# Kernel tuning notes

Measured on AMD Instinct MI355X. Metric: run time of the kernel, lower is better.

The kernel has to match this reference:

```python
"""Hybrid bidirectional encoder trunk (2 layers) applied to two request groups with shared weights.

Each layer:
  x += W_out [ RetentionGroup(n) ++ GQAGroup(n) ],  n = RMSNorm(x), one combined input projection
  x += MemoryCrossAttention(RMSNorm(x), RMSNorm(mem))          (4 heads, 256 memory tokens)
  x += W_down( GELU(a) * u ),  [a|u] = DWConv3(RMSNorm(x) W_up)  (centred depthwise conv over positions)
final RMSNorm.

Inputs:  x_prompt (BATCH, SEQ, D_MODEL), x_sample (DEC_BATCH, DEC_SEQ, D_MODEL),
         mem_prompt (BATCH, 256, D_MODEL), mem_sample (DEC_BATCH, 256, D_MODEL), weights stacked over DEPTH.
Outputs: (y_prompt (BATCH, SEQ, D_MODEL), y_sample (DEC_BATCH, DEC_SEQ, D_MODEL)).
"""
import jax, jax.numpy as jnp
from jax import lax

D_MODEL = 4096
BATCH = 4
SEQ = 2048
DEPTH = 2
DEC_BATCH = 1
DEC_SEQ = 8192

HEAD_DIM = 128
RET_HEADS = 16
ATT_Q_HEADS = 16
ATT_KV_HEADS = 4
GQA_GROUP = ATT_Q_HEADS // ATT_KV_HEADS
RET_W = RET_HEADS * HEAD_DIM
ATT_Q_W = ATT_Q_HEADS * HEAD_DIM
ATT_KV_W = ATT_KV_HEADS * HEAD_DIM
MIX_W = RET_W + ATT_Q_W
IN_PROJ_W = 4 * RET_W + ATT_Q_W + 2 * ATT_KV_W
SPLITS = (RET_W, 2 * RET_W, 3 * RET_W, 4 * RET_W, 4 * RET_W + ATT_Q_W, 4 * RET_W + ATT_Q_W + ATT_KV_W)
RET_CHUNK = 128
Q_BLOCK = 128
GRID_W = 64
ROPE_THETA = 10000.0
MEM_TOKENS = 256
MEM_HEADS = 4
MEM_HEAD_DIM = 128
MEM_W = MEM_HEADS * MEM_HEAD_DIM
D_FF = 11008
CONV_W = 3
EPS = 1e-6


F32 = jnp.float32


def rms_norm(x, g):
    xf = x.astype(F32)
    y = xf * lax.rsqrt(jnp.mean(xf * xf, axis=-1, keepdims=True) + EPS)
    return (y * g.astype(F32)).astype(x.dtype)


def axial_rope_tables(seq_len):
    rows = seq_len // GRID_W
    r, c = jnp.meshgrid(jnp.arange(rows), jnp.arange(GRID_W), indexing="ij")
    r = r.reshape(-1).astype(F32)
    c = c.reshape(-1).astype(F32)
    half = HEAD_DIM // 2
    freqs = ROPE_THETA ** (-jnp.arange(0, half, 2, dtype=F32) / half)
    ang_r = r[:, None] * freqs
    ang_c = c[:, None] * freqs
    return (jnp.cos(ang_r), jnp.sin(ang_r), jnp.cos(ang_c), jnp.sin(ang_c))


def _rotate(x, cos, sin):
    x1, x2 = jnp.split(x, 2, axis=-1)
    cos = cos[:, None, :]
    sin = sin[:, None, :]
    return jnp.concatenate([x1 * cos - x2 * sin, x2 * cos + x1 * sin], axis=-1)


def apply_axial_rope(x, tables):
    cos_r, sin_r, cos_c, sin_c = tables
    xf = x.astype(F32)
    half = HEAD_DIM // 2
    out = jnp.concatenate([_rotate(xf[..., :half], cos_r, sin_r),
                           _rotate(xf[..., half:], cos_c, sin_c)], axis=-1)
    return out.astype(x.dtype)


def retention_one_direction(q, k, v, log_g, strict):
    """Chunkwise-recurrent retention, forward in position order.
    q, k: (B, H, S, dk) f32; v: (B, H, S, dv) f32; log_g: (H,) log decay (<0).
    out[n] = sum_{m<=n (m<n if strict)} gamma^(n-m) (q_n . k_m) v_m
    """
    B, H, S, dk = q.shape
    dv = v.shape[-1]
    nc = S // RET_CHUNK
    qc = q.reshape(B, H, nc, RET_CHUNK, dk)
    kc = k.reshape(B, H, nc, RET_CHUNK, dk)
    vc = v.reshape(B, H, nc, RET_CHUNK, dv)
    idx = jnp.arange(RET_CHUNK, dtype=F32)
    diff = idx[:, None] - idx[None, :]
    mask = (diff > 0) if strict else (diff >= 0)
    decay = jnp.where(mask, jnp.exp(jnp.maximum(diff, 0.0) * log_g[:, None, None]), 0.0)
    scores = jnp.einsum("bhncd,bhnmd->bhncm", qc, kc) * decay[None, :, None]
    intra = jnp.einsum("bhncm,bhnme->bhnce", scores, vc)
    zeta = jnp.exp((RET_CHUNK - 1 - idx)[None, :] * log_g[:, None])
    kv = jnp.einsum("bhnmd,hm,bhnme->nbhde", kc, zeta, vc)
    chunk_decay = jnp.exp(RET_CHUNK * log_g)[None, :, None, None]

    def step(state, kv_n):
        return chunk_decay * state + kv_n, state

    _, prev = lax.scan(step, jnp.zeros((B, H, dk, dv), F32), kv)
    xi = jnp.exp((idx + 1)[None, :] * log_g[:, None])
    inter = jnp.einsum("bhncd,hc,nbhde->bhnce", qc, xi, prev)
    return (intra + inter).reshape(B, H, S, dv)


def bidirectional_retention(q, k, v, g, log_g):
    """q, k, v, g: (B, S, H, dh); log_g: (2, H) forward/backward log decays. Returns (B, S, H*dh)."""
    B, S, H, dh = v.shape
    qf = q.astype(F32).transpose(0, 2, 1, 3)
    kf = (k.astype(F32) * HEAD_DIM ** -0.5).transpose(0, 2, 1, 3)
    vf = v.astype(F32).transpose(0, 2, 1, 3)
    fw = retention_one_direction(qf, kf, vf, log_g[0], False)
    bw = retention_one_direction(qf[:, :, ::-1], kf[:, :, ::-1], vf[:, :, ::-1], log_g[1], True)[:, :, ::-1]
    y = fw + bw
    y = y * lax.rsqrt(jnp.mean(y * y, axis=-1, keepdims=True) + EPS)
    y = y.transpose(0, 2, 1, 3)
    out = jax.nn.silu(g.astype(F32)) * y
    return out.reshape(B, S, H * dh).astype(v.dtype)


def blocked_gqa(q, k, v):
    """Bidirectional grouped-query attention swept in Q_BLOCK-query blocks.
    q: (B, S, HQ, dh); k, v: (B, S, HKV, dh). Returns (B, S, HQ*dh)."""
    B, S, _, dh = q.shape
    nb = S // Q_BLOCK
    qb = q.reshape(B, nb, Q_BLOCK, ATT_KV_HEADS, GQA_GROUP, dh).transpose(1, 0, 3, 4, 2, 5)
    scale = dh ** -0.5

    def one_block(qi):
        s = jnp.einsum("bkgqd,bskd->bkgqs", qi, k, preferred_element_type=F32) * scale
        p = jax.nn.softmax(s, axis=-1)
        return jnp.einsum("bkgqs,bskd->bkgqd", p.astype(v.dtype), v)

    o = lax.map(one_block, qb)
    return o.transpose(1, 0, 4, 2, 3, 5).reshape(B, S, ATT_Q_HEADS * dh)


def memory_cross_attention(xn, memn, w_cq, w_ckv, w_co):
    B, S, _ = xn.shape
    M = memn.shape[1]
    q = (xn @ w_cq).reshape(B, S, MEM_HEADS, MEM_HEAD_DIM)
    kv = (memn @ w_ckv).reshape(B, M, 2, MEM_HEADS, MEM_HEAD_DIM)
    k, v = kv[:, :, 0], kv[:, :, 1]
    s = jnp.einsum("bshd,bmhd->bhsm", q, k, preferred_element_type=F32) * MEM_HEAD_DIM ** -0.5
    p = jax.nn.softmax(s, axis=-1)
    o = jnp.einsum("bhsm,bmhd->bshd", p.astype(v.dtype), v).reshape(B, S, MEM_W)
    return o @ w_co


def conv_gated_ffn(xn, w_up, conv_w, conv_b, w_down):
    h = xn @ w_up
    hp = jnp.pad(h, ((0, 0), (1, 1), (0, 0)))
    c = hp[:, :-2] * conv_w[0] + hp[:, 1:-1] * conv_w[1] + hp[:, 2:] * conv_w[2] + conv_b
    a, u = jnp.split(c, 2, axis=-1)
    return (jax.nn.gelu(a, approximate=False) * u) @ w_down


def encoder_trunk(x, mem, w_in, w_out, ret_decay_logit, q_norm, k_norm, norm_mix, norm_cross,
                  norm_mem, w_cq, w_ckv, w_co, norm_ffn, w_up, conv_w, conv_b, w_down, norm_final):
    B, S, _ = x.shape
    rope = axial_rope_tables(S)
    for l in range(DEPTH):
        n = rms_norm(x, norm_mix[l])
        proj = n @ w_in[l]
        rq, rk, rv, rg, aq, ak, av = jnp.split(proj, SPLITS, axis=-1)
        rq = apply_axial_rope(rq.reshape(B, S, RET_HEADS, HEAD_DIM), rope)
        rk = apply_axial_rope(rk.reshape(B, S, RET_HEADS, HEAD_DIM), rope)
        rv = rv.reshape(B, S, RET_HEADS, HEAD_DIM)
        rg = rg.reshape(B, S, RET_HEADS, HEAD_DIM)
        log_g = jax.nn.log_sigmoid(ret_decay_logit[l].astype(F32))
        ret_out = bidirectional_retention(rq, rk, rv, rg, log_g)
        aq = rms_norm(aq.reshape(B, S, ATT_Q_HEADS, HEAD_DIM), q_norm[l])
        ak = rms_norm(ak.reshape(B, S, ATT_KV_HEADS, HEAD_DIM), k_norm[l])
        aq = apply_axial_rope(aq, rope)
        ak = apply_axial_rope(ak, rope)
        av = av.reshape(B, S, ATT_KV_HEADS, HEAD_DIM)
        att_out = blocked_gqa(aq, ak, av)
        x = x + jnp.concatenate([ret_out, att_out], axis=-1) @ w_out[l]
        memn = rms_norm(mem, norm_mem[l])
        x = x + memory_cross_attention(rms_norm(x, norm_cross[l]), memn, w_cq[l], w_ckv[l], w_co[l])
        x = x + conv_gated_ffn(rms_norm(x, norm_ffn[l]), w_up[l], conv_w[l], conv_b[l], w_down[l])
    return rms_norm(x, norm_final)


def setup_inputs(seed: int = 0) -> dict:
    key = jax.random.key(seed)
    ks = jax.random.split(key, 24)
    nrm = jax.random.normal
    h = jnp.arange(RET_HEADS, dtype=F32)
    base_logit = jnp.log(2.0 ** (5.0 + h) - 1.0)
    return {
        "x_prompt": nrm(ks[0], (BATCH, SEQ, D_MODEL), F32),
        "x_sample": nrm(ks[1], (DEC_BATCH, DEC_SEQ, D_MODEL), F32),
        "mem_prompt": nrm(ks[2], (BATCH, MEM_TOKENS, D_MODEL), F32),
        "mem_sample": nrm(ks[3], (DEC_BATCH, MEM_TOKENS, D_MODEL), F32),
        "w_in": nrm(ks[4], (DEPTH, D_MODEL, IN_PROJ_W), F32) * D_MODEL ** -0.5,
        "w_out": nrm(ks[5], (DEPTH, MIX_W, D_MODEL), F32) * MIX_W ** -0.5,
        "ret_decay_logit": base_logit[None, None, :] + 0.05 * nrm(ks[6], (DEPTH, 2, RET_HEADS), F32),
        "q_norm": 1.0 + 0.02 * nrm(ks[7], (DEPTH, HEAD_DIM), F32),
        "k_norm": 1.0 + 0.02 * nrm(ks[8], (DEPTH, HEAD_DIM), F32),
        "norm_mix": 1.0 + 0.02 * nrm(ks[9], (DEPTH, D_MODEL), F32),
        "norm_cross": 1.0 + 0.02 * nrm(ks[10], (DEPTH, D_MODEL), F32),
        "norm_mem": 1.0 + 0.02 * nrm(ks[11], (DEPTH, D_MODEL), F32),
        "w_cq": nrm(ks[12], (DEPTH, D_MODEL, MEM_W), F32) * D_MODEL ** -0.5,
        "w_ckv": nrm(ks[13], (DEPTH, D_MODEL, 2 * MEM_W), F32) * D_MODEL ** -0.5,
        "w_co": nrm(ks[14], (DEPTH, MEM_W, D_MODEL), F32) * MEM_W ** -0.5,
        "norm_ffn": 1.0 + 0.02 * nrm(ks[15], (DEPTH, D_MODEL), F32),
        "w_up": nrm(ks[16], (DEPTH, D_MODEL, 2 * D_FF), F32) * D_MODEL ** -0.5,
        "conv_w": nrm(ks[17], (DEPTH, CONV_W, 2 * D_FF), F32) * CONV_W ** -0.5,
        "conv_b": 0.02 * nrm(ks[18], (DEPTH, 2 * D_FF), F32),
        "w_down": nrm(ks[19], (DEPTH, D_FF, D_MODEL), F32) * D_FF ** -0.5,
        "norm_final": 1.0 + 0.02 * nrm(ks[20], (D_MODEL,), F32),
    }


def reference(x_prompt, x_sample, mem_prompt, mem_sample, w_in, w_out, ret_decay_logit, q_norm, k_norm,
              norm_mix, norm_cross, norm_mem, w_cq, w_ckv, w_co, norm_ffn, w_up, conv_w, conv_b, w_down,
              norm_final):
    y_prompt = encoder_trunk(x_prompt, mem_prompt, w_in, w_out, ret_decay_logit, q_norm, k_norm, norm_mix,
                             norm_cross, norm_mem, w_cq, w_ckv, w_co, norm_ffn, w_up, conv_w, conv_b, w_down,
                             norm_final)
    y_sample = encoder_trunk(x_sample, mem_sample, w_in, w_out, ret_decay_logit, q_norm, k_norm, norm_mix,
                             norm_cross, norm_mem, w_cq, w_ckv, w_co, norm_ffn, w_up, conv_w, conv_b, w_down,
                             norm_final)
    return (y_prompt, y_sample)
```

## Files before the change

### kernel.hip

```cpp
#include <hip/hip_runtime.h>
#include <cstdio>
#include <cstdint>

#define GAS __attribute__((address_space(1)))
#define LAS __attribute__((address_space(3)))
typedef unsigned short bf16_t;
typedef short bf16x8 __attribute__((ext_vector_type(8)));
typedef short s16x4 __attribute__((ext_vector_type(4)));
typedef float f32x4 __attribute__((ext_vector_type(4)));
typedef float f32x2 __attribute__((ext_vector_type(2)));
typedef float f32x16 __attribute__((ext_vector_type(16)));
typedef unsigned u32x4 __attribute__((ext_vector_type(4)));
typedef unsigned u32x2 __attribute__((ext_vector_type(2)));

constexpr int DM = 4096, MROWS = 16384, NIN = 11264, DFF = 11008, NUP = 22016, MEMROWS = 1280, MEMW = 512;
constexpr float EPS = 1e-6f;
#ifndef MK_N_LAUNCHES
#define MK_N_LAUNCHES 1
#endif

__device__ __forceinline__ unsigned cvt_pk_bf16(float lo, float hi) { unsigned r; asm volatile("v_cvt_pk_bf16_f32 %0, %1, %2" : "=v"(r) : "v"(lo), "v"(hi)); return r; }
__device__ __forceinline__ float bf_lo(unsigned w) { return __uint_as_float(w << 16); }
__device__ __forceinline__ float bf_hi(unsigned w) { return __uint_as_float(w & 0xffff0000u); }
__device__ __forceinline__ float bf2f(bf16_t b) { return __uint_as_float(((unsigned)b) << 16); }
// ... 5 lines not shown

__host__ __device__ __forceinline__ int lds_byte(int r, int c) { const int st = (r >> 4) * 2 + (c >> 5), rr = r & 15, cc = c & 31, ob = rr * 64 + cc * 2; return st * 1024 + (ob ^ (((ob >> 9) & 1) << 5)); }
__host__ __device__ __forceinline__ void stage_rc(int b, int& R, int& C) { const int st = b / 1024, sb = b % 1024, swz = sb ^ (((sb >> 9) & 1) << 5); R = (st >> 1) * 16 + swz / 64; C = (st & 1) * 32 + (swz % 64) / 2; }
__host__ __device__ __forceinline__ int perm32(int rho) { const int n = rho >> 4, i = rho & 15; return 8 * (i >> 2) + 4 * n + (i & 3); }

struct Unit { int pm, pn, kt0, nkt, fin; };
struct Gemm { const bf16_t* A; const bf16_t* Bt; int M, N, K; };

struct StaticOrder {
    int nM, nN, nwg, G, c, pn_inner;
    __host__ __device__ void init(int M, int N, int G_, int c_, int pn_inner_ = 0) { nM = M / BM; nN = N / BM; nwg = nM * nN; G = G_; c = c_; pn_inner = pn_inner_; }
    __host__ __device__ bool next(int i, Unit& u) const { return map((long)i * G + c, u); }
    __host__ __device__ bool map(long L, Unit& u) const {
        if (L >= nwg) return false;
        int wgid = (int)L; { const int q = nwg / NXCD, r = nwg % NXCD, xcd = wgid % NXCD, off = wgid / NXCD; wgid = (xcd < r ? xcd * (q + 1) : r * (q + 1) + (xcd - r) * q) + off; }
        const int nig = WGM * nN, gid = wgid / nig, fm = gid * WGM, gsz = (nM - fm) < WGM ? (nM - fm) : WGM;
        if (pn_inner) { u.pm = fm + ((wgid % nig) / nN); u.pn = (wgid % nig) % nN; } else { u.pm = fm + ((wgid % nig) % gsz); u.pn = (wgid % nig) / gsz; }
        u.kt0 = 0; u.nkt = 0; u.fin = 1; return true;
    }
    __device__ __forceinline__ void a_ready(const Unit&) const {}
    __device__ __forceinline__ void done(const Unit&) const {}
};

struct SplitLastOrder : StaticOrder {
    int full, ntl;
    __device__ bool next(int i, Unit& u) const {
        if (i < full) return StaticOrder::next(i, u);
        if (i > full) return false;
        const int half = G / 2, cc = c < half ? c : c - half;
        if (!map((long)full * G + cc, u)) return false;
        u.nkt = ntl / 2; u.kt0 = c < half ? 0 : ntl / 2; u.fin = c < half ? 2 : 3; return true;
    }
};

#define SPLITK_HANDOFF() \
    if (u.fin == 3) { \
            f32x4* dst = (f32x4*)scr + ((size_t)slot * 32) * 512 + (((wr * 4 + wc) * 4 + fq) * 16 + fr); \
_Pragma("unroll") \
            for (int ai = 0; ai < 2; ++ai) \
_Pragma("unroll") \
                for (int bj = 0; bj < 2; ++bj) \
_Pragma("unroll") \
                    for (int m = 0; m < 4; ++m) \
_Pragma("unroll") \
                        for (int n = 0; n < 2; ++n) { const int k = ((ai * 2 + bj) * 4 + m) * 2 + n; f32x4* p = dst + (size_t)k * 512; \
                            asm volatile("global_store_dwordx4 %0, %1, off sc1" :: "v"(p), "v"(acc[ai][bj][m][n]) : "memory"); } \
// ... 389 lines not shown
#undef PG8_SB
#undef PG8_STAGE
#undef PG8_STAGEB
#undef PG8_LDA
#undef PG8_LDB
#undef PG8_MMA
#undef PG8_WAIT_V
#undef PG8_WAIT_L
#undef PG8_BAR
#undef PG8_SCHED
}
}

namespace att {
constexpr int D = 128, NW = 8, QBLK = 32, KVBLK = 64;
constexpr float SCALE = 0.088388347648318440f;
constexpr float THR = 8.f;
constexpr int SHM_V = KVBLK * D * 2, SHM_K = KVBLK * D * 2, SHM_ATTN = 2 * SHM_V + 2 * SHM_K + NW * 64 * 4;
#define KSWZ(row, colB) ((row) * 256 + ((colB) ^ (((row) & 7) << 4)))
#define SBAR() __builtin_amdgcn_sched_barrier(0)
__device__ __forceinline__ int crow(int r, int hi) { return (r & 3) + 8 * (r >> 2) + 4 * hi; }
__device__ __forceinline__ unsigned cvtpk(float lo, float hi) { unsigned r; asm volatile("v_cvt_pk_bf16_f32 %0, %1, %2" : "=v"(r) : "v"(lo), "v"(hi)); return r; }

template <bool FIXM> __device__ __forceinline__ void partialSM(f32x16& p0, f32x16& p1, float& m_reg, float& mn, float& alpha, float mshC) {
  constexpr float C = SCALE * 1.4426950408889634f;
  if constexpr (FIXM) {
    alpha = 1.f; mn = 0.f;
#pragma unroll
    for (int r = 0; r < 16; ++r) p0[r] = __builtin_amdgcn_exp2f(p0[r]);
    return;
  }
  float pmax = p0[0];
#pragma unroll
  for (int r = 1; r < 16; ++r) pmax = fmaxf(pmax, p0[r]);
#pragma unroll
  for (int r = 0; r < 16; ++r) pmax = fmaxf(pmax, p1[r]);
  { auto rr = __builtin_amdgcn_permlane32_swap(__float_as_uint(pmax), __float_as_uint(pmax), false, false);
    pmax = fmaxf(__uint_as_float(rr[0]), __uint_as_float(rr[1])); }
  if (__builtin_expect(__all(pmax - m_reg <= THR / SCALE), 1)) { mn = m_reg; alpha = 1.f; }
  else { mn = fmaxf(m_reg, pmax); alpha = __builtin_amdgcn_exp2f((m_reg - mn) * C); m_reg = mn; }
  float mnC = -mn * C;
#pragma unroll
  for (int r = 0; r < 16; ++r) p0[r] = fmaf(p0[r], C, mnC);
#pragma unroll
  for (int r = 0; r < 16; ++r) p1[r] = fmaf(p1[r], C, mnC);
#pragma unroll
  for (int r = 0; r < 16; ++r) p0[r] = __builtin_amdgcn_exp2f(p0[r]);
}
__device__ __forceinline__ void finishSM(f32x16& p0, f32x16& p1, float alpha, float& l_reg, bf16x8& pa0, bf16x8& pa1, bf16x8& pa2, bf16x8& pa3) {
#pragma unroll
// ... 3 lines not shown
  for (int r = 0; r < 16; ++r) ps += p0[r];
#pragma unroll
  for (int r = 0; r < 16; ++r) ps += p1[r];
  { auto rr = __builtin_amdgcn_permlane32_swap(__float_as_uint(ps), __float_as_uint(ps), false, false);
    ps = __uint_as_float(rr[0]) + __uint_as_float(rr[1]); }
  l_reg = l_reg * alpha + ps;
#define PK4(P, BASE, OUT) do { unsigned a0 = cvtpk(P[BASE + 0], P[BASE + 1]), a1 = cvtpk(P[BASE + 2], P[BASE + 3]);   \
    unsigned b0 = cvtpk(P[BASE + 4], P[BASE + 5]), b1 = cvtpk(P[BASE + 6], P[BASE + 7]);                              \
    auto r0 = __builtin_amdgcn_permlane32_swap(a0, b0, false, false); auto r1 = __builtin_amdgcn_permlane32_swap(a1, b1, false, false); \
    u32x4 w = {r0[0], r1[0], r0[1], r1[1]}; OUT = *reinterpret_cast<bf16x8*>(&w); } while (0)
  PK4(p0, 0, pa0); PK4(p0, 8, pa1); PK4(p1, 0, pa2); PK4(p1, 8, pa3);
#undef PK4
}
__device__ __forceinline__ void qkt(f32x16& p0, f32x16& p1, const LAS unsigned char* Ks, const bf16x8* qr, int r32, int hi, float init = 0.f) {
#pragma unroll
  for (int r = 0; r < 16; ++r) { p0[r] = init; p1[r] = init; }
#pragma unroll
  for (int d0 = 0; d0 < 8; ++d0) { int cb = (d0 * 16 + hi * 8) * 2;
    bf16x8 b0 = *reinterpret_cast<const LAS bf16x8*>(Ks + KSWZ(r32, cb));
    bf16x8 b1 = *reinterpret_cast<const LAS bf16x8*>(Ks + KSWZ(32 + r32, cb));
    p0 = __builtin_amdgcn_mfma_f32_32x32x16_bf16(b0, qr[d0], p0, 0, 0, 0);
    p1 = __builtin_amdgcn_mfma_f32_32x32x16_bf16(b1, qr[d0], p1, 0, 0, 0); }
}
__device__ __forceinline__ int v_st(int k, int c) { const int kk = (k & ~0xC) | ((k & 4) << 1) | ((k & 8) >> 1); return ((kk >> 3) * 4 + (c >> 5)) * 512 + ((kk & 7) * 32 + (c & 31)) * 2; }
__device__ __forceinline__ int v_rd_base(int lane) { return ((lane & 3) << 3) | (((lane >> 2) & 3) << 6) | (((lane >> 4) & 1) << 5) | (((lane >> 5) & 1) << 8); }
constexpr int v_rd_off(int d0, int ks, int half) { return d0 * 512 + ks * 4096 + half * 2048; }
template <int OFF> __device__ __forceinline__ s16x4 tr_read(int vb) {
  s16x4 r; asm volatile("ds_read_b64_tr_b16 %0, %1 offset:%2" : "=&v"(r) : "v"(vb), "i"(OFF) : "memory"); return r;
}
template <int D0> __device__ __forceinline__ void pv_one(f32x16& od, int vb, bf16x8 pa0, bf16x8 pa1, bf16x8 pa2, bf16x8 pa3) {
  const s16x4 l0 = tr_read<v_rd_off(D0, 0, 0)>(vb), h0 = tr_read<v_rd_off(D0, 0, 1)>(vb), l1 = tr_read<v_rd_off(D0, 1, 0)>(vb), h1 = tr_read<v_rd_off(D0, 1, 1)>(vb);
  const s16x4 l2 = tr_read<v_rd_off(D0, 2, 0)>(vb), h2 = tr_read<v_rd_off(D0, 2, 1)>(vb), l3 = tr_read<v_rd_off(D0, 3, 0)>(vb), h3 = tr_read<v_rd_off(D0, 3, 1)>(vb);
  asm volatile("s_waitcnt lgkmcnt(0)" ::: "memory"); SBAR();
#define PK(L, H) (bf16x8){L[0], L[1], L[2], L[3], H[0], H[1], H[2], H[3]}
  od = __builtin_amdgcn_mfma_f32_32x32x16_bf16(pa0, PK(l0, h0), od, 0, 0, 0);
  od = __builtin_amdgcn_mfma_f32_32x32x16_bf16(pa1, PK(l1, h1), od, 0, 0, 0);
  od = __builtin_amdgcn_mfma_f32_32x32x16_bf16(pa2, PK(l2, h2), od, 0, 0, 0);
  od = __builtin_amdgcn_mfma_f32_32x32x16_bf16(pa3, PK(l3, h3), od, 0, 0, 0);
#undef PK
}
__device__ __forceinline__ void pv_d0(f32x16* o, int vb, bf16x8 pa0, bf16x8 pa1, bf16x8 pa2, bf16x8 pa3) {
  pv_one<0>(o[0], vb, pa0, pa1, pa2, pa3); pv_one<1>(o[1], vb, pa0, pa1, pa2, pa3); pv_one<2>(o[2], vb, pa0, pa1, pa2, pa3); pv_one<3>(o[3], vb, pa0, pa1, pa2, pa3);
}

template <int LDQ, int LDK, int LDO, bool FIXM = false>
__device__ __forceinline__ void attn_dense_body(const bf16_t* __restrict__ Qb, const bf16_t* __restrict__ Kh, const bf16_t* __restrict__ Vh,
                                                bf16_t* __restrict__ Ob, int seq, LAS unsigned char* lds, float mshC = 0.f) {
  int tid_ = threadIdx.x; asm volatile("" : "+v"(tid_)); const int tid = tid_, wid = tid >> 6, lane = tid & 63, r32 = lane & 31, hi = lane >> 5;
  LAS unsigned char* V_lds = lds; LAS unsigned char* K_lds = lds + 2 * SHM_V;
  LAS float* ws = (LAS float*)(lds + 2 * SHM_V + 2 * SHM_K) + wid * 64; LAS float* li_l = ws; LAS float* al_l = ws + 32;
  float m_reg = -1e30f, l_reg = 0; f32x16 o[4] = {}; bf16x8 qr[8];
  const bf16_t* Qw = Qb + (long)(wid * QBLK + r32) * LDQ + hi * 8;
#pragma unroll
  for (int d0 = 0; d0 < 8; ++d0) { qr[d0] = *reinterpret_cast<const bf16x8*>(Qw + d0 * 16);
    if constexpr (FIXM) { constexpr float C = SCALE * 1.4426950408889634f; const u32x4 q = __builtin_bit_cast(u32x4, qr[d0]); u32x4 s;
      s.x = cvt_pk_bf16(bf_lo(q.x) * C, bf_hi(q.x) * C); s.y = cvt_pk_bf16(bf_lo(q.y) * C, bf_hi(q.y) * C); s.z = cvt_pk_bf16(bf_lo(q.z) * C, bf_hi(q.z) * C); s.w = cvt_pk_bf16(bf_lo(q.w) * C, bf_hi(q.w) * C);
      qr[d0] = __builtin_bit_cast(bf16x8, s); } }
  const int sr = tid >> 4, sc = (tid & 15) * 8, vst0 = v_st(sr, sc), vst1 = v_st(32 + sr, sc);
  const int vb0 = (int)(uintptr_t)V_lds + v_rd_base(lane);
  struct { bf16x8 vs0, vs1, ks0, ks1; } sr_[2];
#define SLOAD(i, k0) do { sr_[i].vs0 = *reinterpret_cast<const bf16x8*>(&Vh[(long)((k0) + sr) * LDK + sc]); sr_[i].vs1 = *reinterpret_cast<const bf16x8*>(&Vh[(long)((k0) + 32 + sr) * LDK + sc]); \
    sr_[i].ks0 = *reinterpret_cast<const bf16x8*>(&Kh[(long)((k0) + sr) * LDK + sc]); sr_[i].ks1 = *reinterpret_cast<const bf16x8*>(&Kh[(long)((k0) + 32 + sr) * LDK + sc]); } while (0)
#define SWRITE(b, i) do { *(LAS bf16x8*)(V_lds + (b) * SHM_V + vst0) = sr_[i].vs0;          \
    *(LAS bf16x8*)(V_lds + (b) * SHM_V + vst1) = sr_[i].vs1; int kc = sc * 2;               \
    *(LAS bf16x8*)(K_lds + (b) * SHM_K + KSWZ(sr, kc)) = sr_[i].ks0;                       \
    *(LAS bf16x8*)(K_lds + (b) * SHM_K + KSWZ(32 + sr, kc)) = sr_[i].ks1; } while (0)
#define SWAIT() asm volatile("s_waitcnt vmcnt(4)" ::: "memory")
#define RESC(a) do { if constexpr (!FIXM) if (__any((a) < 1.f)) { if (hi == 0) al_l[r32] = (a); asm volatile("s_waitcnt lgkmcnt(0)" ::: "memory"); \
    _Pragma("unroll") for (int d = 0; d < 4; ++d) _Pragma("unroll") for (int r = 0; r < 16; ++r) o[d][r] *= al_l[crow(r, hi)]; } } while (0)
  f32x16 pA0, pA1, pB0, pB1; float mnA, mnB, alA, alB; bf16x8 pa0, pa1, pa2, pa3; const int NT = seq / KVBLK;
  constexpr int SE = 0, SO = 1;
  SLOAD(SE, 0); asm volatile("s_waitcnt vmcnt(0)" ::: "memory"); SWRITE(0, SE); __syncthreads();
  qkt(pA0, pA1, K_lds, qr, r32, hi); partialSM<FIXM>(pA0, pA1, m_reg, mnA, alA, mshC);
  SLOAD(SO, KVBLK); if (2 < NT) SLOAD(SE, 2 * KVBLK);
  SWAIT(); SWRITE(1, SO); __syncthreads();
  if (tid >= 256) __builtin_amdgcn_s_setprio(1);
  for (int j = 1; j + 1 < NT; j += 2) {
    SBAR(); qkt(pB0, pB1, K_lds + SHM_K, qr, r32, hi);
    finishSM(pA0, pA1, alA, l_reg, pa0, pa1, pa2, pa3); SBAR();
    SLOAD(SO, (j + 2) * KVBLK); SBAR();
    pv_d0(o, vb0, pa0, pa1, pa2, pa3); partialSM<FIXM>(pB0, pB1, m_reg, mnB, alB, mshC);
    __syncthreads(); SWAIT(); SWRITE(0, SE);
    RESC(alB); __syncthreads();
    SBAR(); qkt(pA0, pA1, K_lds, qr, r32, hi);
    finishSM(pB0, pB1, alB, l_reg, pa0, pa1, pa2, pa3); SBAR();
    if (j + 3 < NT) SLOAD(SE, (j + 3) * KVBLK); SBAR();
    pv_d0(o, vb0 + (int)SHM_V, pa0, pa1, pa2, pa3); partialSM<FIXM>(pA0, pA1, m_reg, mnA, alA, mshC);
    __syncthreads(); SWAIT(); SWRITE(1, SO);
    RESC(alA); __syncthreads();
  }
  __builtin_amdgcn_s_setprio(0);
  SBAR(); qkt(pB0, pB1, K_lds + SHM_K, qr, r32, hi);
  finishSM(pA0, pA1, alA, l_reg, pa0, pa1, pa2, pa3); SBAR();
  pv_d0(o, vb0, pa0, pa1, pa2, pa3); partialSM<FIXM>(pB0, pB1, m_reg, mnB, alB, mshC);
  __syncthreads(); RESC(alB);
  finishSM(pB0, pB1, alB, l_reg, pa0, pa1, pa2, pa3); SBAR();
  pv_d0(o, vb0 + (int)SHM_V, pa0, pa1, pa2, pa3);
  if (hi == 0) li_l[r32] = l_reg; asm volatile("s_waitcnt lgkmcnt(0)" ::: "memory");
  float rli[16];
#pragma unroll
  for (int r = 0; r < 16; ++r) rli[r] = __builtin_amdgcn_rcpf(li_l[crow(r, hi)]);
  bf16_t* Ow = Ob + (long)(wid * QBLK) * LDO;
#pragma unroll
  for (int r = 0; r < 16; ++r) { int orow = crow(r, hi);
#pragma unroll
    for (int d0 = 0; d0 < 4; ++d0) Ow[(long)orow * LDO + d0 * 32 + r32] = f2bf(o[d0][r] * rli[r]); }
#undef SLOAD
#undef SWRITE
#undef SWAIT
#undef RESC
}
}


constexpr int NWAVES = 8, NTHREADS = 512;
constexpr int N_LAUNCHES = MK_N_LAUNCHES;
constexpr int NPHASES = 27;
constexpr size_t MiB = 1u << 20;
constexpr size_t WS_CTL = 0, CTL_ZERO_BYTES = 1 * MiB;
constexpr size_t WS_ROPE = 1 * MiB, WS_MEMSS = 1 * MiB + 65536;
constexpr size_t WS_WIN = 2 * MiB, WS_WOUT = 178 * MiB, WS_WCQ = 242 * MiB, WS_WCKV = 250 * MiB, WS_WCO = 266 * MiB, WS_WUP = 274 * MiB, WS_WDOWN = 618 * MiB;
constexpr size_t WS_XB = 790 * MiB, WS_PROJ = 918 * MiB, WS_MIX = 1270 * MiB, WS_CQ = 1398 * MiB, WS_CO = 1414 * MiB, WS_MEMB = 1430 * MiB, WS_MKV = 1440 * MiB;
constexpr size_t WS_GH = 1446 * MiB, WS_HB = 1790 * MiB, WS_U = 1812 * MiB, WS_SS = 2068 * MiB, WS_END = 2196 * MiB;
static_assert(WS_WIN + 2ull * NIN * DM * 2 <= WS_WOUT && WS_WUP + 2ull * NUP * DM * 2 <= WS_WDOWN && WS_WDOWN + 2ull * DM * DFF * 2 <= WS_XB, "ws map (weights)");
static_assert(WS_PROJ + (size_t)MROWS * NIN * 2 <= WS_MIX && WS_GH + (size_t)MROWS * DFF * 2 <= WS_HB && WS_HB + 64ull * 4 * NUP * 4 <= WS_U && WS_U + 2ull * 2048 * 16384 * 2 <= WS_SS, "ws map (activations)");
constexpr int CW_BAR = 4096;
constexpr size_t CTL_SSQ = 65536;
static_assert(CTL_SSQ + 7ull * 16384 * 8 <= CTL_ZERO_BYTES, "ssq inside the memset region");
constexpr int RING_BYTES = 131072, XL_OFF = 131072, MISC_OFF = 143360, LDS_BYTES = 147456;
constexpr int RS = 136, RSB = RS * 2, RTB = 128 * RSB;
static_assert(4 * RTB + 1024 <= MISC_OFF && XL_OFF + 8192 + 4096 <= MISC_OFF && MISC_OFF + 128 <= LDS_BYTES, "LDS map");

// ... 317 lines not shown
                const float rs = __builtin_amdgcn_rsqf((RSUM[i * 2] + RSUM[i * 2 + 1]) * (1.0f / 128.0f) + EPS);
#pragma unroll
                for (int b = 0; b < 4; ++b) Ys[i * YS + 64 * wc2 + 16 * b + lr] = y[a][b][r] * rs; }
        __syncthreads();
#pragma unroll
        for (int p = 0; p < 4; ++p) { const int idx = tid + 512 * p, j = idx >> 4, cc = (idx & 15) * 8;
            const f32x4 y0 = *(const LAS f32x4*)(Ys + j * YS + cc), y1 = *(const LAS f32x4*)(Ys + j * YS + cc + 4);
            const u32x4 gg = gv[p];
            const float gt[8] = {bf_lo(gg.x), bf_hi(gg.x), bf_lo(gg.y), bf_hi(gg.y), bf_lo(gg.z), bf_hi(gg.z), bf_lo(gg.w), bf_hi(gg.w)};
            float o[8];
#pragma unroll
            for (int e = 0; e < 8; ++e) { const float sg = gt[e] * __builtin_amdgcn_rcpf(1.0f + __builtin_amdgcn_exp2f(-gt[e] * 1.4426950408889634f)); o[e] = sg * (e < 4 ? y0[e & 3] : y1[e & 3]); }
            u32x4 wv; wv.x = cvt_pk_bf16(o[0], o[1]); wv.y = cvt_pk_bf16(o[2], o[3]); wv.z = cvt_pk_bf16(o[4], o[5]); wv.w = cvt_pk_bf16(o[6], o[7]);
            *(u32x4*)(MIX + ((size_t)r0 * DM + h * 128) + (unsigned)(j * DM + cc)) = wv; }
        __syncthreads();
    }
#undef RET_LOAD_QK
#undef RET_LANE_IDS
}

#ifndef PROBE
#define PROBE 0
#endif
constexpr int REP_P0 = PROBE == 1 ? 2 : 1, REP_R1 = PROBE == 2 ? 2 : 1, REP_R2 = PROBE == 7 ? 2 : 1, REP_R3 = PROBE == 8 ? 2 : 1, REP_G5 = PROBE == 3 ? 2 : 1, REP_ATT = PROBE == 4 ? 2 : 1, REP_G1 = PROBE == 5 ? 2 : 1, REP_PREP0 = PROBE == 6 ? 2 : 1, XTRA_G6 = PROBE == 9, XTRA_G2 = PROBE == 10, XTRA_G4 = PROBE == 11, XTRA_G5P = PROBE == 12; constexpr int XTRA_BARS = PROBE == 13 ? 20 : 0; constexpr int REP_SMALL = PROBE == 14 ? 2 : 1; constexpr bool XTRA_HOTG2 = PROBE == 15, XTRA_G5NULL = PROBE == 16, XTRA_G2NULL = PROBE == 17;
constexpr int CW_FIN = 245760;
static_assert((size_t)CW_FIN * 4 >= CTL_SSQ + 7ull * 16384 * 8 && (size_t)CW_FIN * 4 + 64 * 64 <= CTL_ZERO_BYTES, "panel counters inside the memset region");
constexpr bool FUSE_FINAL = (MK_N_LAUNCHES == 1);
constexpr int CW_SPLIT = 8192;
template <class T> __device__ __forceinline__ T* opq(T* p) { GAS T* q = (GAS T*)p; asm volatile("" : "+s"(q)); return (T*)q; }
__global__ void __launch_bounds__(NTHREADS, 2) trunk_fwd(Args args) {
    extern __shared__ __attribute__((aligned(16))) unsigned char lds_raw[];
    LAS unsigned char* lds = (LAS unsigned char*)lds_raw;
    volatile LAS unsigned* MISC = (volatile LAS unsigned*)(lds + MISC_OFF);
    const int G = gridDim.x; const int bx = blockIdx.x; const int vcu = (G % 8 == 0) ? (bx % 8) * (G / 8) + bx / 8 : bx;
#define WSP(T, off) ((T*)(wsp + (off)))
#define ctl WSP(unsigned, WS_CTL)
#define SSQ WSP(unsigned long long, WS_CTL + CTL_SSQ)
#define ROPE WSP(f32x2, WS_ROPE)
#define MEMSS WSP(float, WS_MEMSS)
#define LG2 WSP(float, WS_MEMSS + 8192)
#define WIN WSP(bf16_t, WS_WIN)
#define WOUT WSP(bf16_t, WS_WOUT)
#define WCQ WSP(bf16_t, WS_WCQ)
#define WCKV WSP(bf16_t, WS_WCKV)
#define WCO WSP(bf16_t, WS_WCO)
#define WUP WSP(bf16_t, WS_WUP)
#define WDOWN WSP(bf16_t, WS_WDOWN)
#define XB WSP(bf16_t, WS_XB)
#define PROJ WSP(bf16_t, WS_PROJ)
#define MIX WSP(bf16_t, WS_MIX)
// ... 161 lines not shown
        }
        SEAM(pb + 6);
        if (INL(7)) {
            PHASE_LOCALS
            for (int rep = 0; rep < REP_SMALL; ++rep)
            for (int u = vcu; u < 256; u += G) { const int rb = u >> 2, h = u & 3, b = rb < 32 ? (rb >> 3) : 4;
                const bf16_t* Kh = MKV + (size_t)(b * 256) * 2048 + l * 1024 + h * 128;
                att::attn_dense_body<MEMW, 2048, MEMW>(CQ + (size_t)(rb * 256) * MEMW + h * 128, Kh, Kh + 512, CO + (size_t)(rb * 256) * MEMW + h * 128, 256, lds);
                __syncthreads(); }
        }
        SEAM(pb + 7);
        if (INL(8)) {
            PHASE_LOCALS
            pg8::Gemm g{opq(CO), opq(WCO + (size_t)l * DM * MEMW), MROWS, DM, MEMW}; pg8::StaticOrder S; S.init(MROWS, DM, G, bx);
            pg8::EpiRes E{XB, SSQ + (3 * l + 2) * MROWS};
            if (XTRA_G4) { pg8::EpiRes E2{(bf16_t*)UU, (unsigned long long*)HB}; pg8::gemm_phase<pg8::EpiRes, pg8::StaticOrder, true, true>(lds, lds + XL_OFF, g, S, E2); }
            pg8::gemm_phase<pg8::EpiRes, pg8::StaticOrder, true, true>(lds, lds + XL_OFF, g, S, E);
        }
        SEAM(pb + 8);
        if (INL(9)) {
            PHASE_LOCALS
            pg8::Gemm g{opq(XB), opq(WUP + (size_t)l * NUP * DM), MROWS, NUP, DM}; pg8::SplitLastOrder S; S.init(MROWS, NUP, G, bx); S.full = (G == 256) ? 21 : 1000000; S.ntl = DM / 64;
            pg8::EpiConv E{wsp, WS_GH, WS_HB, WS_CTL + CTL_SSQ + (size_t)(3 * l + 2) * MROWS * 8, conv_w + (size_t)l * 3 * NUP, conv_b + (size_t)l * NUP, (unsigned long long*)UU, ctl + CW_SPLIT + l * 128 * 16, bx & 127};
            if (XTRA_G5NULL) { pg8::EpiNull E0{(float*)UU}; pg8::gemm_phase<pg8::EpiNull, pg8::StaticOrder, true, true>(lds, lds + XL_OFF, g, S, E0); }
            if (XTRA_G5P) { pg8::EpiProj E2{PROJ, NIN, SSQ + (3 * l + 2) * MROWS, nullptr, nullptr, nullptr, 0}; pg8::gemm_phase<pg8::EpiProj, pg8::StaticOrder, true, true>(lds, lds + XL_OFF, g, S, E2); }
            for (int rep = 0; rep < REP_G5; ++rep) pg8::gemm_phase<pg8::EpiConv, pg8::SplitLastOrder, true, true>(lds, lds + XL_OFF, g, S, E);
            if (XTRA_HOTG2) { pg8::Gemm g2{opq(MIX), opq(WOUT + (size_t)l * DM * DM), MROWS, DM, DM}; pg8::StaticOrder S2; S2.init(MROWS, DM, G, bx);
                pg8::EpiRes E2{(bf16_t*)UU, (unsigned long long*)(UU + (size_t)MROWS * DM)}; pg8::gemm_phase<pg8::EpiRes, pg8::StaticOrder, true, true>(lds, lds + XL_OFF, g2, S2, E2); }
        }
        SEAM(pb + 9);
        if (INL(10)) {
            PHASE_LOCALS
            const float* cw = conv_w + (size_t)l * 3 * NUP; const float* cbp = conv_b + (size_t)l * NUP;
            for (int rep = 0; rep < REP_SMALL; ++rep)
            for (int task = bx * NTHREADS + tid; task < 128 * (DFF / 4); task += G * NTHREADS) {
                const int cq = task % (DFF / 4), rt = task / (DFF / 4), pm = rt >> 1, which = rt & 1, c = cq * 4;
                const bool is_start = (pm % 8 == 0) && (pm <= 32), is_end = ((pm % 8 == 7) && (pm < 32)) || (pm == 63);
                const float* hp; const float* hc; const float* hn; bool zp = false, zn = false;
                if (which == 0) { hp = HB + (size_t)((pm > 0 ? pm - 1 : 0) * 4 + 3) * NUP; zp = is_start; hc = HB + (size_t)(pm * 4 + 0) * NUP; hn = HB + (size_t)(pm * 4 + 1) * NUP; }
                else { hp = HB + (size_t)(pm * 4 + 2) * NUP; hc = HB + (size_t)(pm * 4 + 3) * NUP; hn = HB + (size_t)((pm < 63 ? pm + 1 : 63) * 4 + 0) * NUP; zn = is_end; }
                const f32x4 z4 = {0.f, 0.f, 0.f, 0.f};
                const f32x4 pa = zp ? z4 : *(const f32x4*)(hp + c), pu = zp ? z4 : *(const f32x4*)(hp + DFF + c);
                const f32x4 ca = *(const f32x4*)(hc + c), cu = *(const f32x4*)(hc + DFF + c);
                const f32x4 na = zn ? z4 : *(const f32x4*)(hn + c), nu = zn ? z4 : *(const f32x4*)(hn + DFF + c);
                const f32x4 va = *(const f32x4*)(cw + c) * pa + *(const f32x4*)(cw + NUP + c) * ca + *(const f32x4*)(cw + 2 * NUP + c) * na + *(const f32x4*)(cbp + c);
                const f32x4 vu = *(const f32x4*)(cw + DFF + c) * pu + *(const f32x4*)(cw + NUP + DFF + c) * cu + *(const f32x4*)(cw + 2 * NUP + DFF + c) * nu + *(const f32x4*)(cbp + DFF + c);
// ... 53 lines not shown
```

Before: 12.98 ms.

## Re-pipeline attention K/V staging and interleave exp with QK and PV MFMAs

Restructures the dense attention inner loop so K and V tiles are loaded and written to LDS separately with staggered prefetch, reducing held registers and a barrier per iteration. For the fixed-max path it adds a fused QK^T routine that overlaps the exp2, row-sum and bf16 packing of the previous tile with the next tile's MFMAs, and a PV routine that interleaves transposed V reads with MFMAs and the exp of the next scores. It also disables the fused final phase and adds probe-only alias-order GEMM experiments. The tighter interleaving risks register pressure and scheduling hazards, and disabling FUSE_FINAL may add a separate pass.

Measured after the change: 12.93 ms. Within noise of the previous version (-0.4%).

```diff
diff --git a/kernel.hip b/kernel.hip
--- a/kernel.hip
+++ b/kernel.hip
@@ -51,6 +51,10 @@
     __device__ __forceinline__ void done(const Unit&) const {}
 };
 
+struct AliasOrder : StaticOrder {
+    int am, an;
+    __device__ bool next(int i, Unit& u) const { const bool r = StaticOrder::next(i, u); u.pm &= am; u.pn &= an; return r; }
+};
 struct SplitLastOrder : StaticOrder {
     int full, ntl;
     __device__ bool next(int i, Unit& u) const {
@@ -486,10 +490,10 @@
 __device__ __forceinline__ int crow(int r, int hi) { return (r & 3) + 8 * (r >> 2) + 4 * hi; }
 __device__ __forceinline__ unsigned cvtpk(float lo, float hi) { unsigned r; asm volatile("v_cvt_pk_bf16_f32 %0, %1, %2" : "=v"(r) : "v"(lo), "v"(hi)); return r; }
 
-template <bool FIXM> __device__ __forceinline__ void partialSM(f32x16& p0, f32x16& p1, float& m_reg, float& mn, float& alpha, float mshC) {
+template <bool FIXM, bool NOEXP = false> __device__ __forceinline__ void partialSM(f32x16& p0, f32x16& p1, float& m_reg, float& mn, float& alpha, float mshC) {
   constexpr float C = SCALE * 1.4426950408889634f;
   if constexpr (FIXM) {
-    alpha = 1.f; mn = 0.f;
+    alpha = 1.f; mn = 0.f; if constexpr (NOEXP) return;
 #pragma unroll
     for (int r = 0; r < 16; ++r) p0[r] = __builtin_amdgcn_exp2f(p0[r]);
     return;
@@ -539,6 +543,33 @@
     p0 = __builtin_amdgcn_mfma_f32_32x32x16_bf16(b0, qr[d0], p0, 0, 0, 0);
     p1 = __builtin_amdgcn_mfma_f32_32x32x16_bf16(b1, qr[d0], p1, 0, 0, 0); }
 }
+#define QF_PK4(P, BASE, OUT) do { unsigned a0 = cvtpk(P[BASE + 0], P[BASE + 1]), a1 = cvtpk(P[BASE + 2], P[BASE + 3]);   \
+    unsigned b0 = cvtpk(P[BASE + 4], P[BASE + 5]), b1 = cvtpk(P[BASE + 6], P[BASE + 7]);                              \
+    auto r0 = __builtin_amdgcn_permlane32_swap(a0, b0, false, false); auto r1 = __builtin_amdgcn_permlane32_swap(a1, b1, false, false); \
+    u32x4 w = {r0[0], r1[0], r0[1], r1[1]}; OUT = *reinterpret_cast<bf16x8*>(&w); } while (0)
+#define QF_KRD(D0, X0, X1) do { X0 = *reinterpret_cast<const LAS bf16x8*>(Ks + KSWZ(r32, ((D0) * 16 + hi * 8) * 2)); X1 = *reinterpret_cast<const LAS bf16x8*>(Ks + KSWZ(32 + r32, ((D0) * 16 + hi * 8) * 2)); } while (0)
+#define QF_STEP(D0, X0, X1) do { SBAR(); q0 = __builtin_amdgcn_mfma_f32_32x32x16_bf16(X0, qr[D0], q0, 0, 0, 0); q1 = __builtin_amdgcn_mfma_f32_32x32x16_bf16(X1, qr[D0], q1, 0, 0, 0); \
+    if ((D0) + 2 < 8) QF_KRD((D0) + 2, X0, X1);                                                                                                                       \
+    p1[2 * (D0)] = __builtin_amdgcn_exp2f(p1[2 * (D0)]); p1[2 * (D0) + 1] = __builtin_amdgcn_exp2f(p1[2 * (D0) + 1]); psa += p0[2 * (D0)]; psb += p0[2 * (D0) + 1];     \
+    if ((D0) >= 1) { psa += p1[2 * (D0) - 2]; psb += p1[2 * (D0) - 1]; }                                                                                              \
+    if ((D0) == 0) QF_PK4(p0, 0, pa0); if ((D0) == 1) QF_PK4(p0, 8, pa1); if ((D0) == 5) QF_PK4(p1, 0, pa2); } while (0)
+__device__ __forceinline__ void qk_fin(f32x16& q0, f32x16& q1, const LAS unsigned char* Ks, const bf16x8* qr, int r32, int hi,
+                                       f32x16& p0, f32x16& p1, float& l_reg, bf16x8& pa0, bf16x8& pa1, bf16x8& pa2, bf16x8& pa3) {
+#pragma unroll
+  for (int r = 0; r < 16; ++r) { q0[r] = 0.f; q1[r] = 0.f; }
+  bf16x8 ka0, ka1, kb0, kb1; float psa = 0.f, psb = 0.f;
+  QF_KRD(0, ka0, ka1); QF_KRD(1, kb0, kb1);
+  QF_STEP(0, ka0, ka1); QF_STEP(1, kb0, kb1); QF_STEP(2, ka0, ka1); QF_STEP(3, kb0, kb1); QF_STEP(4, ka0, ka1); QF_STEP(5, kb0, kb1); QF_STEP(6, ka0, ka1); QF_STEP(7, kb0, kb1);
+  SBAR();
+  psa += p1[14]; psb += p1[15]; QF_PK4(p1, 8, pa3);
+  float ps = psa + psb;
+  { auto rr = __builtin_amdgcn_permlane32_swap(__float_as_uint(ps), __float_as_uint(ps), false, false);
+    ps = __uint_as_float(rr[0]) + __uint_as_float(rr[1]); }
+  l_reg += ps;
+}
+#undef QF_PK4
+#undef QF_KRD
+#undef QF_STEP
 __device__ __forceinline__ int v_st(int k, int c) { const int kk = (k & ~0xC) | ((k & 4) << 1) | ((k & 8) >> 1); return ((kk >> 3) * 4 + (c >> 5)) * 512 + ((kk & 7) * 32 + (c & 31)) * 2; }
 __device__ __forceinline__ int v_rd_base(int lane) { return ((lane & 3) << 3) | (((lane >> 2) & 3) << 6) | (((lane >> 4) & 1) << 5) | (((lane >> 5) & 1) << 8); }
 constexpr int v_rd_off(int d0, int ks, int half) { return d0 * 512 + ks * 4096 + half * 2048; }
@@ -559,6 +590,27 @@
 __device__ __forceinline__ void pv_d0(f32x16* o, int vb, bf16x8 pa0, bf16x8 pa1, bf16x8 pa2, bf16x8 pa3) {
   pv_one<0>(o[0], vb, pa0, pa1, pa2, pa3); pv_one<1>(o[1], vb, pa0, pa1, pa2, pa3); pv_one<2>(o[2], vb, pa0, pa1, pa2, pa3); pv_one<3>(o[3], vb, pa0, pa1, pa2, pa3);
 }
+template <int OFF> __device__ __forceinline__ s16x4 tr_rd(const LAS unsigned char* vb) { return __builtin_amdgcn_ds_read_tr16_b64_v4i16((LAS s16x4*)(vb + OFF)); }
+#define PV_READS(P, D0) P[0] = tr_rd<v_rd_off(D0, 0, 0)>(vb); P[1] = tr_rd<v_rd_off(D0, 0, 1)>(vb); P[2] = tr_rd<v_rd_off(D0, 1, 0)>(vb); P[3] = tr_rd<v_rd_off(D0, 1, 1)>(vb); \
+                        P[4] = tr_rd<v_rd_off(D0, 2, 0)>(vb); P[5] = tr_rd<v_rd_off(D0, 2, 1)>(vb); P[6] = tr_rd<v_rd_off(D0, 3, 0)>(vb); P[7] = tr_rd<v_rd_off(D0, 3, 1)>(vb);
+#define PV_PK(L, H) (bf16x8){L[0], L[1], L[2], L[3], H[0], H[1], H[2], H[3]}
+#define PV_MMA(OD, P) OD = __builtin_amdgcn_mfma_f32_32x32x16_bf16(pa0, PV_PK(P[0], P[1]), OD, 0, 0, 0); OD = __builtin_amdgcn_mfma_f32_32x32x16_bf16(pa1, PV_PK(P[2], P[3]), OD, 0, 0, 0); \
+                      OD = __builtin_amdgcn_mfma_f32_32x32x16_bf16(pa2, PV_PK(P[4], P[5]), OD, 0, 0, 0); OD = __builtin_amdgcn_mfma_f32_32x32x16_bf16(pa3, PV_PK(P[6], P[7]), OD, 0, 0, 0);
+#define PV_EXP4(B) do { if constexpr (EXPS) { _Pragma("unroll") for (int r = (B); r < (B) + 4; ++r) pn[r] = __builtin_amdgcn_exp2f(pn[r]); } } while (0)
+template <bool EXPS> __device__ __forceinline__ void pv_pipe(f32x16* o, const LAS unsigned char* vb, bf16x8 pa0, bf16x8 pa1, bf16x8 pa2, bf16x8 pa3, f32x16& pn) {
+  s16x4 A[8], B[8];
+  PV_READS(A, 0) PV_READS(B, 1)
+  SBAR(); PV_MMA(o[0], A) PV_EXP4(0); SBAR();
+  PV_READS(A, 2)
+  SBAR(); PV_MMA(o[1], B) PV_EXP4(4); SBAR();
+  PV_READS(B, 3)
+  SBAR(); PV_MMA(o[2], A) PV_EXP4(8); SBAR();
+  PV_MMA(o[3], B) PV_EXP4(12);
+}
+#undef PV_READS
+#undef PV_PK
+#undef PV_MMA
+#undef PV_EXP4
 
 template <int LDQ, int LDK, int LDO, bool FIXM = false>
 __device__ __forceinline__ void attn_dense_body(const bf16_t* __restrict__ Qb, const bf16_t* __restrict__ Kh, const bf16_t* __restrict__ Vh,
@@ -573,44 +625,36 @@
     if constexpr (FIXM) { constexpr float C = SCALE * 1.4426950408889634f; const u32x4 q = __builtin_bit_cast(u32x4, qr[d0]); u32x4 s;
       s.x = cvt_pk_bf16(bf_lo(q.x) * C, bf_hi(q.x) * C); s.y = cvt_pk_bf16(bf_lo(q.y) * C, bf_hi(q.y) * C); s.z = cvt_pk_bf16(bf_lo(q.z) * C, bf_hi(q.z) * C); s.w = cvt_pk_bf16(bf_lo(q.w) * C, bf_hi(q.w) * C);
       qr[d0] = __builtin_bit_cast(bf16x8, s); } }
-  const int sr = tid >> 4, sc = (tid & 15) * 8, vst0 = v_st(sr, sc), vst1 = v_st(32 + sr, sc);
-  const int vb0 = (int)(uintptr_t)V_lds + v_rd_base(lane);
-  struct { bf16x8 vs0, vs1, ks0, ks1; } sr_[2];
-#define SLOAD(i, k0) do { sr_[i].vs0 = *reinterpret_cast<const bf16x8*>(&Vh[(long)((k0) + sr) * LDK + sc]); sr_[i].vs1 = *reinterpret_cast<const bf16x8*>(&Vh[(long)((k0) + 32 + sr) * LDK + sc]); \
-    sr_[i].ks0 = *reinterpret_cast<const bf16x8*>(&Kh[(long)((k0) + sr) * LDK + sc]); sr_[i].ks1 = *reinterpret_cast<const bf16x8*>(&Kh[(long)((k0) + 32 + sr) * LDK + sc]); } while (0)
-#define SWRITE(b, i) do { *(LAS bf16x8*)(V_lds + (b) * SHM_V + vst0) = sr_[i].vs0;          \
-    *(LAS bf16x8*)(V_lds + (b) * SHM_V + vst1) = sr_[i].vs1; int kc = sc * 2;               \
-    *(LAS bf16x8*)(K_lds + (b) * SHM_K + KSWZ(sr, kc)) = sr_[i].ks0;                       \
-    *(LAS bf16x8*)(K_lds + (b) * SHM_K + KSWZ(32 + sr, kc)) = sr_[i].ks1; } while (0)
-#define SWAIT() asm volatile("s_waitcnt vmcnt(4)" ::: "memory")
+  const int sr = tid >> 4, sc = (tid & 15) * 8, vst0 = v_st(sr, sc), vst1 = v_st(32 + sr, sc), kc = sc * 2;
+  const LAS unsigned char* vbp = V_lds + v_rd_base(lane); const int vb0 = (int)(uintptr_t)V_lds + v_rd_base(lane);
+  bf16x8 kr0, kr1, vr0, vr1;
+#define KLOAD(k0) do { kr0 = *reinterpret_cast<const bf16x8*>(&Kh[(long)((k0) + sr) * LDK + sc]); kr1 = *reinterpret_cast<const bf16x8*>(&Kh[(long)((k0) + 32 + sr) * LDK + sc]); } while (0)
+#define VLOAD(k0) do { vr0 = *reinterpret_cast<const bf16x8*>(&Vh[(long)((k0) + sr) * LDK + sc]); vr1 = *reinterpret_cast<const bf16x8*>(&Vh[(long)((k0) + 32 + sr) * LDK + sc]); } while (0)
+#define KWRITE(b) do { *(LAS bf16x8*)(K_lds + (b) * SHM_K + KSWZ(sr, kc)) = kr0; *(LAS bf16x8*)(K_lds + (b) * SHM_K + KSWZ(32 + sr, kc)) = kr1; } while (0)
+#define VWRITE(b) do { *(LAS bf16x8*)(V_lds + (b) * SHM_V + vst0) = vr0; *(LAS bf16x8*)(V_lds + (b) * SHM_V + vst1) = vr1; } while (0)
 #define RESC(a) do { if constexpr (!FIXM) if (__any((a) < 1.f)) { if (hi == 0) al_l[r32] = (a); asm volatile("s_waitcnt lgkmcnt(0)" ::: "memory"); \
     _Pragma("unroll") for (int d = 0; d < 4; ++d) _Pragma("unroll") for (int r = 0; r < 16; ++r) o[d][r] *= al_l[crow(r, hi)]; } } while (0)
   f32x16 pA0, pA1, pB0, pB1; float mnA, mnB, alA, alB; bf16x8 pa0, pa1, pa2, pa3; const int NT = seq / KVBLK;
-  constexpr int SE = 0, SO = 1;
-  SLOAD(SE, 0); asm volatile("s_waitcnt vmcnt(0)" ::: "memory"); SWRITE(0, SE); __syncthreads();
+  KLOAD(0); VLOAD(0); KWRITE(0); VWRITE(0); KLOAD(KVBLK); VLOAD(KVBLK); __syncthreads();
   qkt(pA0, pA1, K_lds, qr, r32, hi); partialSM<FIXM>(pA0, pA1, m_reg, mnA, alA, mshC);
-  SLOAD(SO, KVBLK); if (2 < NT) SLOAD(SE, 2 * KVBLK);
-  SWAIT(); SWRITE(1, SO); __syncthreads();
+  KWRITE(1); KLOAD(2 * KVBLK);
   if (tid >= 256) __builtin_amdgcn_s_setprio(1);
-  for (int j = 1; j + 1 < NT; j += 2) {
-    SBAR(); qkt(pB0, pB1, K_lds + SHM_K, qr, r32, hi);
-    finishSM(pA0, pA1, alA, l_reg, pa0, pa1, pa2, pa3); SBAR();
-    SLOAD(SO, (j + 2) * KVBLK); SBAR();
-    pv_d0(o, vb0, pa0, pa1, pa2, pa3); partialSM<FIXM>(pB0, pB1, m_reg, mnB, alB, mshC);
-    __syncthreads(); SWAIT(); SWRITE(0, SE);
-    RESC(alB); __syncthreads();
-    SBAR(); qkt(pA0, pA1, K_lds, qr, r32, hi);
-    finishSM(pB0, pB1, alB, l_reg, pa0, pa1, pa2, pa3); SBAR();
-    if (j + 3 < NT) SLOAD(SE, (j + 3) * KVBLK); SBAR();
-    pv_d0(o, vb0 + (int)SHM_V, pa0, pa1, pa2, pa3); partialSM<FIXM>(pA0, pA1, m_reg, mnA, alA, mshC);
-    __syncthreads(); SWAIT(); SWRITE(1, SO);
-    RESC(alA); __syncthreads();
+  for (int j = 0; j + 2 < NT; j += 2) {
+    __syncthreads(); KWRITE(0); VWRITE(1); KLOAD((j + 3) * KVBLK); VLOAD((j + 2) * KVBLK);
+    SBAR(); if constexpr (FIXM) qk_fin(pB0, pB1, K_lds + SHM_K, qr, r32, hi, pA0, pA1, l_reg, pa0, pa1, pa2, pa3);
+    else { qkt(pB0, pB1, K_lds + SHM_K, qr, r32, hi); finishSM(pA0, pA1, alA, l_reg, pa0, pa1, pa2, pa3); } SBAR();
+    pv_pipe<FIXM>(o, vbp, pa0, pa1, pa2, pa3, pB0); partialSM<FIXM, true>(pB0, pB1, m_reg, mnB, alB, mshC); RESC(alB);
+    __syncthreads(); KWRITE(1); VWRITE(0); if (j + 4 < NT) KLOAD((j + 4) * KVBLK); VLOAD((j + 3) * KVBLK);
+    SBAR(); if constexpr (FIXM) qk_fin(pA0, pA1, K_lds, qr, r32, hi, pB0, pB1, l_reg, pa0, pa1, pa2, pa3);
+    else { qkt(pA0, pA1, K_lds, qr, r32, hi); finishSM(pB0, pB1, alB, l_reg, pa0, pa1, pa2, pa3); } SBAR();
+    pv_pipe<FIXM>(o, vbp + SHM_V, pa0, pa1, pa2, pa3, pA0); partialSM<FIXM, true>(pA0, pA1, m_reg, mnA, alA, mshC); RESC(alA);
   }
   __builtin_amdgcn_s_setprio(0);
+  __syncthreads(); VWRITE(1);
   SBAR(); qkt(pB0, pB1, K_lds + SHM_K, qr, r32, hi);
   finishSM(pA0, pA1, alA, l_reg, pa0, pa1, pa2, pa3); SBAR();
-  pv_d0(o, vb0, pa0, pa1, pa2, pa3); partialSM<FIXM>(pB0, pB1, m_reg, mnB, alB, mshC);
-  __syncthreads(); RESC(alB);
+  pv_d0(o, vb0, pa0, pa1, pa2, pa3); partialSM<FIXM>(pB0, pB1, m_reg, mnB, alB, mshC); RESC(alB);
+  __syncthreads();
   finishSM(pB0, pB1, alB, l_reg, pa0, pa1, pa2, pa3); SBAR();
   pv_d0(o, vb0 + (int)SHM_V, pa0, pa1, pa2, pa3);
   if (hi == 0) li_l[r32] = l_reg; asm volatile("s_waitcnt lgkmcnt(0)" ::: "memory");
@@ -622,9 +666,10 @@
   for (int r = 0; r < 16; ++r) { int orow = crow(r, hi);
 #pragma unroll
     for (int d0 = 0; d0 < 4; ++d0) Ow[(long)orow * LDO + d0 * 32 + r32] = f2bf(o[d0][r] * rli[r]); }
-#undef SLOAD
-#undef SWRITE
-#undef SWAIT
+#undef KLOAD
+#undef VLOAD
+#undef KWRITE
+#undef VWRITE
 #undef RESC
 }
 }
@@ -988,10 +1033,10 @@
 #ifndef PROBE
 #define PROBE 0
 #endif
-constexpr int REP_P0 = PROBE == 1 ? 2 : 1, REP_R1 = PROBE == 2 ? 2 : 1, REP_R2 = PROBE == 7 ? 2 : 1, REP_R3 = PROBE == 8 ? 2 : 1, REP_G5 = PROBE == 3 ? 2 : 1, REP_ATT = PROBE == 4 ? 2 : 1, REP_G1 = PROBE == 5 ? 2 : 1, REP_PREP0 = PROBE == 6 ? 2 : 1, XTRA_G6 = PROBE == 9, XTRA_G2 = PROBE == 10, XTRA_G4 = PROBE == 11, XTRA_G5P = PROBE == 12; constexpr int XTRA_BARS = PROBE == 13 ? 20 : 0; constexpr int REP_SMALL = PROBE == 14 ? 2 : 1; constexpr bool XTRA_HOTG2 = PROBE == 15, XTRA_G5NULL = PROBE == 16, XTRA_G2NULL = PROBE == 17;
+constexpr int REP_P0 = PROBE == 1 ? 2 : 1, REP_R1 = PROBE == 2 ? 2 : 1, REP_R2 = PROBE == 7 ? 2 : 1, REP_R3 = PROBE == 8 ? 2 : 1, REP_G5 = PROBE == 3 ? 2 : 1, REP_ATT = PROBE == 4 ? 3 : 1, REP_G1 = PROBE == 5 ? 2 : 1, REP_PREP0 = PROBE == 6 ? 2 : 1, XTRA_G6 = PROBE == 9, XTRA_G2 = PROBE == 10, XTRA_G4 = PROBE == 11, XTRA_G5P = PROBE == 12; constexpr int XTRA_BARS = PROBE == 13 ? 20 : 0; constexpr int REP_SMALL = PROBE == 14 ? 2 : 1; constexpr bool XTRA_HOTG2 = PROBE == 15, XTRA_G5NULL = PROBE == 16, XTRA_G2NULL = PROBE == 17;
 constexpr int CW_FIN = 245760;
 static_assert((size_t)CW_FIN * 4 >= CTL_SSQ + 7ull * 16384 * 8 && (size_t)CW_FIN * 4 + 64 * 64 <= CTL_ZERO_BYTES, "panel counters inside the memset region");
-constexpr bool FUSE_FINAL = (MK_N_LAUNCHES == 1);
+constexpr bool FUSE_FINAL = false && (MK_N_LAUNCHES == 1);
 constexpr int CW_SPLIT = 8192;
 template <class T> __device__ __forceinline__ T* opq(T* p) { GAS T* q = (GAS T*)p; asm volatile("" : "+s"(q)); return (T*)q; }
 __global__ void __launch_bounds__(NTHREADS, 2) trunk_fwd(Args args) {
@@ -1199,6 +1244,7 @@
             PHASE_LOCALS
             pg8::Gemm g{opq(XB), opq(WUP + (size_t)l * NUP * DM), MROWS, NUP, DM}; pg8::SplitLastOrder S; S.init(MROWS, NUP, G, bx); S.full = (G == 256) ? 21 : 1000000; S.ntl = DM / 64;
             pg8::EpiConv E{wsp, WS_GH, WS_HB, WS_CTL + CTL_SSQ + (size_t)(3 * l + 2) * MROWS * 8, conv_w + (size_t)l * 3 * NUP, conv_b + (size_t)l * NUP, (unsigned long long*)UU, ctl + CW_SPLIT + l * 128 * 16, bx & 127};
+            if (PROBE == 19 || PROBE == 20) { pg8::AliasOrder SA; SA.init(MROWS, NUP, G, bx); SA.am = PROBE == 20 ? 7 : ~0; SA.an = PROBE == 19 ? 3 : ~0; pg8::EpiNull E0{(float*)UU}; pg8::gemm_phase<pg8::EpiNull, pg8::AliasOrder, true, true>(lds, lds + XL_OFF, g, SA, E0); }
             if (XTRA_G5NULL) { pg8::EpiNull E0{(float*)UU}; pg8::gemm_phase<pg8::EpiNull, pg8::StaticOrder, true, true>(lds, lds + XL_OFF, g, S, E0); }
             if (XTRA_G5P) { pg8::EpiProj E2{PROJ, NIN, SSQ + (3 * l + 2) * MROWS, nullptr, nullptr, nullptr, 0}; pg8::gemm_phase<pg8::EpiProj, pg8::StaticOrder, true, true>(lds, lds + XL_OFF, g, S, E2); }
             for (int rep = 0; rep < REP_G5; ++rep) pg8::gemm_phase<pg8::EpiConv, pg8::SplitLastOrder, true, true>(lds, lds + XL_OFF, g, S, E);
```
